# Kernel tuning notes

Measured on AMD Instinct MI355X. Metric: run time of the kernel, lower is better.

The kernel has to match this reference:

```python
"""Hybrid decoder block: parallel head groups (forgetting attention + chunked causal
spatial-gating MLP) sharing one combined input projection and one output projection,
followed by a dense squared-ReLU channel MLP, pre-RMSNorm everywhere, final RMSNorm.

Inputs:  x (BATCH, SEQ, D_MODEL) float32, per-layer parameters stacked on a leading DEPTH axis.
Output:  (BATCH, SEQ, D_MODEL)
"""
import jax, jax.numpy as jnp
from jax import lax
import numpy as np

D_MODEL = 2048
BATCH = 4
SEQ = 4096
DEPTH = 1

HEAD_DIM = 128
D_ATTN = D_MODEL // 2
N_ATTN_HEADS = D_ATTN // HEAD_DIM
D_GMLP = D_MODEL - D_ATTN
N_GMLP_HEADS = D_GMLP // HEAD_DIM
D_MIX = D_ATTN + D_GMLP
CHUNK = 128
Q_BLOCK = 128
D_FF = 4 * D_MODEL
EPS = 1e-6


def rmsnorm(x, g):
    xf = x.astype(jnp.float32)
    y = xf * lax.rsqrt(jnp.mean(xf * xf, axis=-1, keepdims=True) + EPS)
    return (y * g.astype(jnp.float32)).astype(x.dtype)


def layernorm(x, g, b):
    xf = x.astype(jnp.float32)
    mu = jnp.mean(xf, axis=-1, keepdims=True)
    xc = xf - mu
    y = xc * lax.rsqrt(jnp.mean(xc * xc, axis=-1, keepdims=True) + EPS)
    return (y * g.astype(jnp.float32) + b.astype(jnp.float32)).astype(x.dtype)


def forgetting_attention(q, k, v, log_f):
    """q,k,v: (B,S,H,D); log_f: (B,S,H) float32 log forget gates.
    logit[t,s] = q_t.k_s/sqrt(D) + F[t] - F[s], F = cumsum(log f); causal."""
    B, S, H, D = q.shape
    nb = S // Q_BLOCK
    scale = 1.0 / np.sqrt(D).astype(np.float32)
    F = jnp.cumsum(log_f, axis=1).transpose(0, 2, 1)
    q_blocks = q.reshape(B, nb, Q_BLOCK, H, D).transpose(1, 0, 2, 3, 4)
    F_blocks = F.reshape(B, H, nb, Q_BLOCK).transpose(2, 0, 1, 3)
    k_pos = jnp.arange(S)

    def one_block(args):
        qi, Fq, i = args
        s = jnp.einsum('bqhd,bkhd->bhqk', qi, k, preferred_element_type=jnp.float32) * scale
        s = s + Fq[..., :, None] - F[:, :, None, :]
        q_pos = i * Q_BLOCK + jnp.arange(Q_BLOCK)
        causal = k_pos[None, :] <= q_pos[:, None]
        s = jnp.where(causal[None, None], s, -jnp.inf)
        p = jax.nn.softmax(s, axis=-1)
        return jnp.einsum('bhqk,bkhd->bqhd', p.astype(v.dtype), v)

    out = lax.map(one_block, (q_blocks, F_blocks, jnp.arange(nb)))
    return out.transpose(1, 0, 2, 3, 4).reshape(B, S, H * D)


def chunked_spatial_gating(zu, zv, ln_g, ln_b, w_s, b_s):
    """gMLP spatial gating unit, multi-head, within chunks of CHUNK positions.
    zu, zv: (B,S,D_GMLP); w_s: (H,C,C) masked lower-triangular; b_s: (H,C)."""
    B, S, _ = zu.shape
    nc = S // CHUNK
    u = jax.nn.gelu(zu)
    v = layernorm(jax.nn.gelu(zv), ln_g, ln_b)
    v = v.reshape(B, nc, CHUNK, N_GMLP_HEADS, HEAD_DIM)
    w_causal = jnp.tril(w_s)
    mix = jnp.einsum('hts,bcshd->bcthd', w_causal.astype(v.dtype), v)
    mix = mix + b_s.T[None, None, :, :, None]
    out = u.reshape(B, nc, CHUNK, N_GMLP_HEADS, HEAD_DIM) * mix
    return out.reshape(B, S, D_GMLP)


def setup_inputs(seed: int = 0) -> dict:
    key = jax.random.key(seed)
    ks = jax.random.split(key, 20)
    L = DEPTH
    nrm = jax.random.normal
    x = nrm(ks[0], (BATCH, SEQ, D_MODEL), jnp.float32)
    norm_mix_g = 1.0 + 0.02 * nrm(ks[1], (L, D_MODEL), jnp.float32)
    w_qkv = nrm(ks[2], (L, D_MODEL, 3 * D_ATTN), jnp.float32) * D_MODEL ** -0.5
    w_f = nrm(ks[3], (L, D_MODEL, N_ATTN_HEADS), jnp.float32) * 0.1 * D_MODEL ** -0.5
    w_g = nrm(ks[4], (L, D_MODEL, 2 * D_GMLP), jnp.float32) * D_MODEL ** -0.5
    w_in = jnp.concatenate([w_qkv, w_f, w_g], axis=-1)
    b_f = jax.random.uniform(ks[5], (L, N_ATTN_HEADS), jnp.float32, 1.0, 5.0)
    gmlp_ln_g = 1.0 + 0.02 * nrm(ks[6], (L, D_GMLP), jnp.float32)
    gmlp_ln_b = 0.02 * nrm(ks[7], (L, D_GMLP), jnp.float32)
    w_s = nrm(ks[8], (L, N_GMLP_HEADS, CHUNK, CHUNK), jnp.float32) * CHUNK ** -0.5
    b_s = 1.0 + 0.1 * nrm(ks[9], (L, N_GMLP_HEADS, CHUNK), jnp.float32)
    attn_out_g = 1.0 + 0.02 * nrm(ks[10], (L, D_ATTN), jnp.float32)
    gmlp_out_g = 1.0 + 0.02 * nrm(ks[11], (L, D_GMLP), jnp.float32)
    w_out = nrm(ks[12], (L, D_MIX, D_MODEL), jnp.float32) * D_MIX ** -0.5
    norm_ffn_g = 1.0 + 0.02 * nrm(ks[13], (L, D_MODEL), jnp.float32)
    w_ff1 = nrm(ks[14], (L, D_MODEL, D_FF), jnp.float32) * D_MODEL ** -0.5
    w_ff2 = nrm(ks[15], (L, D_FF, D_MODEL), jnp.float32) * D_FF ** -0.5
    norm_final_g = 1.0 + 0.02 * nrm(ks[16], (D_MODEL,), jnp.float32)
    return {"x": x, "norm_mix_g": norm_mix_g, "w_in": w_in, "b_f": b_f,
            "gmlp_ln_g": gmlp_ln_g, "gmlp_ln_b": gmlp_ln_b, "w_s": w_s, "b_s": b_s,
            "attn_out_g": attn_out_g, "gmlp_out_g": gmlp_out_g, "w_out": w_out,
            "norm_ffn_g": norm_ffn_g, "w_ff1": w_ff1, "w_ff2": w_ff2,
            "norm_final_g": norm_final_g}


def reference(x, norm_mix_g, w_in, b_f, gmlp_ln_g, gmlp_ln_b, w_s, b_s,
              attn_out_g, gmlp_out_g, w_out, norm_ffn_g, w_ff1, w_ff2, norm_final_g):
    B, S, _ = x.shape
    for l in range(DEPTH):
        h = rmsnorm(x, norm_mix_g[l])
        z = jnp.einsum('bsd,de->bse', h, w_in[l])
        o1 = D_ATTN; o2 = 2 * D_ATTN; o3 = 3 * D_ATTN; o4 = o3 + N_ATTN_HEADS
        q = z[..., :o1].reshape(B, S, N_ATTN_HEADS, HEAD_DIM)
        k = z[..., o1:o2].reshape(B, S, N_ATTN_HEADS, HEAD_DIM)
        v = z[..., o2:o3].reshape(B, S, N_ATTN_HEADS, HEAD_DIM)
        log_f = jax.nn.log_sigmoid(z[..., o3:o4].astype(jnp.float32) + b_f[l].astype(jnp.float32))
        zu = z[..., o4:o4 + D_GMLP]
        zv = z[..., o4 + D_GMLP:]
        attn = forgetting_attention(q, k, v, log_f)
        gm = chunked_spatial_gating(zu, zv, gmlp_ln_g[l], gmlp_ln_b[l], w_s[l], b_s[l])
        merged = jnp.concatenate([rmsnorm(attn, attn_out_g[l]),
                                  rmsnorm(gm, gmlp_out_g[l])], axis=-1)
        x = x + jnp.einsum('bse,ed->bsd', merged, w_out[l])
        h2 = rmsnorm(x, norm_ffn_g[l])
        a = jax.nn.relu(jnp.einsum('bsd,df->bsf', h2, w_ff1[l]))
        x = x + jnp.einsum('bsf,fd->bsd', a * a, w_ff2[l])
    return rmsnorm(x, norm_final_g)
```

## Files before the change

### kernel.hip

```cpp
#include <hip/hip_runtime.h>
#include <hip/hip_cooperative_groups.h>
#include <hip/hip_bf16.h>
#include <cstdio>
#include <cstdint>
#include <cmath>
namespace pg8 {
#define PG8_LAS __attribute__((address_space(3)))
typedef unsigned short bf16_t;
typedef short bf16x8 __attribute__((ext_vector_type(8)));
typedef float f32x4 __attribute__((ext_vector_type(4)));
typedef unsigned u32x4 __attribute__((ext_vector_type(4)));
constexpr int BM = 256, BK = 64, HALF = 128, HTB = HALF * BK * 2  , STAGE_BYTES = 8 * HTB, NXCD = 8, WGM = 4;

__host__ __device__ __forceinline__ int lds_byte(int r, int c) { const int st = (r >> 4) * 2 + (c >> 5), rr = r & 15, cc = c & 31, ob = rr * 64 + cc * 2; return st * 1024 + (ob ^ (((ob >> 9) & 1) << 5)); }
__host__ __device__ __forceinline__ void stage_rc(int b, int& R, int& C) { const int st = b / 1024, sb = b % 1024, swz = sb ^ (((sb >> 9) & 1) << 5); R = (st >> 1) * 16 + swz / 64; C = (st & 1) * 32 + (swz % 64) / 2; }
__host__ __device__ __forceinline__ int perm32(int rho) { const int n = rho >> 4, i = rho & 15; return 8 * (i >> 2) + 4 * n + (i & 3); }

struct Unit { int pm, pn; };
struct Gemm { const bf16_t* A; const bf16_t* Bt; int M, N, K; };

struct StaticOrder {
    int nM, nN, nwg, G, c;
    __host__ __device__ void init(int M, int N, int G_, int c_) { nM = M / BM; nN = N / BM; nwg = nM * nN; G = G_; c = c_; }
    __host__ __device__ bool next(int i, Unit& u) const {
        const long L = (long)i * G + c; if (L >= nwg) return false;
        int wgid = (int)L; { const int q = nwg / NXCD, r = nwg % NXCD, xcd = wgid % NXCD, off = wgid / NXCD; wgid = (xcd < r ? xcd * (q + 1) : r * (q + 1) + (xcd - r) * q) + off; }
        const int nig = WGM * nN, gid = wgid / nig, fm = gid * WGM, gsz = (nM - fm) < WGM ? (nM - fm) : WGM;
        u.pm = fm + ((wgid % nig) % gsz); u.pn = (wgid % nig) / gsz; return true;
    }
    __device__ __forceinline__ void a_ready(const Unit&) const {}
    __device__ __forceinline__ void done(const Unit&) const {}
};

__device__ __forceinline__ unsigned cvt_pk_bf16(float lo, float hi) { unsigned r; asm volatile("v_cvt_pk_bf16_f32 %0, %1, %2" : "=v"(r) : "v"(lo), "v"(hi)); return r; }
typedef float f32x2 __attribute__((ext_vector_type(2)));
typedef unsigned u32x2 __attribute__((ext_vector_type(2)));
__device__ __forceinline__ float gelu_tanh(float v) {
    const float t = v * (1.0f + 0.044715f * v * v);
    const float e = __builtin_amdgcn_exp2f(-2.302208198f * t);
    return v * __builtin_amdgcn_rcpf(1.0f + e);
}
constexpr int SEQ_ = 4096, NH_ = 8;
struct EpiIn {
    static constexpr bool PERM = true, AFTER_DRAIN = false, MIDHOOK = false;
    bf16_t* Q; bf16_t* Kk; bf16_t* V; bf16_t* U; bf16_t* Y; float* lnst;
    __device__ __forceinline__ void operator()(const f32x4 (&acc)[2][2][4][2], const Unit& u, int wr, int wc, int fr, int fq) const {
        const int grp = u.pn >> 2, sub = u.pn & 3;
        const int row0 = u.pm * BM + wr * 64 + fr;
        if (grp < 3) {
            bf16_t* base = Q + (size_t)grp * (size_t)(16u << 20);
#pragma unroll
            for (int ai = 0; ai < 2; ++ai)
#pragma unroll
                for (int m = 0; m < 4; ++m) { const int row = row0 + ai * HALF + m * 16; const int b = row / SEQ_, s = row % SEQ_;
#pragma unroll
                    for (int bj = 0; bj < 2; ++bj) { const int head = sub * 2 + bj;
                        bf16_t* p = base + ((size_t)(b * NH_ + head) * SEQ_ + s) * 128 + wc * 32 + 8 * fq;
                        const f32x4 v0 = acc[ai][bj][m][0], v1 = acc[ai][bj][m][1];
                        u32x4 w; w.x = cvt_pk_bf16(v0[0], v0[1]); w.y = cvt_pk_bf16(v0[2], v0[3]); w.z = cvt_pk_bf16(v1[0], v1[1]); w.w = cvt_pk_bf16(v1[2], v1[3]);
                        *(u32x4*)p = w; } }
        } else {
            bf16_t* base = Q + (size_t)grp * (size_t)(16u << 20);
#pragma unroll
            for (int ai = 0; ai < 2; ++ai)
#pragma unroll
                for (int m = 0; m < 4; ++m) { const int row = row0 + ai * HALF + m * 16;
                    bf16_t* rowp = base + (size_t)row * 1024 + sub * 256 + wc * 32 + 8 * fq;
                    float s1 = 0.f, s2 = 0.f;
#pragma unroll
                    for (int bj = 0; bj < 2; ++bj) { const f32x4 v0 = acc[ai][bj][m][0], v1 = acc[ai][bj][m][1];
                        u32x4 w; w.x = cvt_pk_bf16(gelu_tanh(v0[0]), gelu_tanh(v0[1])); w.y = cvt_pk_bf16(gelu_tanh(v0[2]), gelu_tanh(v0[3]));
                        w.z = cvt_pk_bf16(gelu_tanh(v1[0]), gelu_tanh(v1[1])); w.w = cvt_pk_bf16(gelu_tanh(v1[2]), gelu_tanh(v1[3]));
                        *(u32x4*)(rowp + bj * HALF) = w;
                        if (grp == 4) {
#pragma unroll
                            for (int e = 0; e < 4; ++e) { const float lo = __uint_as_float(w[e] << 16), hi = __uint_as_float(w[e] & 0xffff0000u); s1 += lo + hi; s2 += lo * lo + hi * hi; } } }
                    if (grp == 4) { s1 += __shfl_xor(s1, 16); s1 += __shfl_xor(s1, 32); s2 += __shfl_xor(s2, 16); s2 += __shfl_xor(s2, 32);
                        if (fq == 0) *(f32x2*)(lnst + ((size_t)row * 16 + sub * 4 + wc) * 2) = (f32x2){s1, s2}; } }
        }
    }
};
struct EpiRes {
    static constexpr bool PERM = true, AFTER_DRAIN = false, MIDHOOK = true;
    const float* X; bf16_t* X1b; const PG8_LAS f32x2* tab;
    __device__ __forceinline__ void mid(f32x4 (&acc)[2][2][4][2], int ui, int wr, int fr) const {
#pragma unroll
        for (int ai = 0; ai < 2; ++ai)
#pragma unroll
            for (int m = 0; m < 4; ++m) { const float ratio = tab[ui * BM + ai * HALF + wr * 64 + m * 16 + fr].x;
#pragma unroll
                for (int bj = 0; bj < 2; ++bj)
#pragma unroll
                    for (int n = 0; n < 2; ++n) acc[ai][bj][m][n] = acc[ai][bj][m][n] * ratio; }
    }
    __device__ __forceinline__ void operator()(const f32x4 (&acc)[2][2][4][2], const Unit& u, int ui, int wr, int wc, int fr, int fq) const {
        const int row0 = u.pm * BM + wr * 64 + fr, col0 = u.pn * BM + wc * 32 + 8 * fq;
#pragma unroll
        for (int ai = 0; ai < 2; ++ai)
#pragma unroll
            for (int m = 0; m < 4; ++m) { const size_t off = (size_t)(row0 + ai * HALF + m * 16) * 2048 + col0; const float rsg = tab[ui * BM + ai * HALF + wr * 64 + m * 16 + fr].y;
#pragma unroll
                for (int bj = 0; bj < 2; ++bj) { const f32x4 o0 = *(const f32x4*)(X + off + bj * HALF) + acc[ai][bj][m][0] * rsg, o1 = *(const f32x4*)(X + off + bj * HALF + 4) + acc[ai][bj][m][1] * rsg;
                    u32x4 w; w.x = cvt_pk_bf16(o0[0], o0[1]); w.y = cvt_pk_bf16(o0[2], o0[3]); w.z = cvt_pk_bf16(o1[0], o1[1]); w.w = cvt_pk_bf16(o1[2], o1[3]);
                    *(u32x4*)(X1b + off + bj * HALF) = w; } }
    }
};
struct EpiRelu2 {
    static constexpr bool PERM = true, AFTER_DRAIN = false, MIDHOOK = false;
    bf16_t* O; int ldc;
    __device__ __forceinline__ void operator()(const f32x4 (&acc)[2][2][4][2], const Unit& u, int wr, int wc, int fr, int fq) const {
        const int row0 = u.pm * BM + wr * 64 + fr, col0 = u.pn * BM + wc * 32 + 8 * fq;
#pragma unroll
        for (int ai = 0; ai < 2; ++ai)
#pragma unroll
            for (int m = 0; m < 4; ++m) { bf16_t* rowp = O + (size_t)(row0 + ai * HALF + m * 16) * ldc + col0;
#pragma unroll
                for (int bj = 0; bj < 2; ++bj) { f32x4 v0 = acc[ai][bj][m][0], v1 = acc[ai][bj][m][1];
#pragma unroll
                    for (int e = 0; e < 4; ++e) { const float a = fmaxf(v0[e], 0.f), b = fmaxf(v1[e], 0.f); v0[e] = a * a; v1[e] = b * b; }
                    u32x4 w; w.x = cvt_pk_bf16(v0[0], v0[1]); w.y = cvt_pk_bf16(v0[2], v0[3]); w.z = cvt_pk_bf16(v1[0], v1[1]); w.w = cvt_pk_bf16(v1[2], v1[3]);
                    *(u32x4*)(rowp + bj * HALF) = w; } }
    }
};
struct EpiY16 {
    static constexpr bool PERM = true, AFTER_DRAIN = false, MIDHOOK = false;
    bf16_t* Yo;
    __device__ __forceinline__ void operator()(const f32x4 (&acc)[2][2][4][2], const Unit& u, int wr, int wc, int fr, int fq) const {
        const int row0 = u.pm * BM + wr * 64 + fr, col0 = u.pn * BM + wc * 32 + 8 * fq;
#pragma unroll
        for (int ai = 0; ai < 2; ++ai)
#pragma unroll
            for (int m = 0; m < 4; ++m) { bf16_t* rowp = Yo + (size_t)(row0 + ai * HALF + m * 16) * 2048 + col0;
#pragma unroll
                for (int bj = 0; bj < 2; ++bj) { const f32x4 v0 = acc[ai][bj][m][0], v1 = acc[ai][bj][m][1];
                    u32x4 w; w.x = cvt_pk_bf16(v0[0], v0[1]); w.y = cvt_pk_bf16(v0[2], v0[3]); w.z = cvt_pk_bf16(v1[0], v1[1]); w.w = cvt_pk_bf16(v1[2], v1[3]);
                    *(u32x4*)(rowp + bj * HALF) = w; } }
    }
};

template <class Epi, class Sched, bool ALIGN_EPI = false, bool SP2 = false>
__device__ __forceinline__ void gemm_phase(PG8_LAS unsigned char* lds, const Gemm g, const Sched& S, const Epi& E, const int tid) {
    const int wid = __builtin_amdgcn_readfirstlane(tid >> 6), lane = tid & 63, wr = wid >> 2, wc = wid & 3, fr = lane & 15, fq = lane >> 4;
    const int K = g.K, nt = K / BK;
    unsigned voffA[2], voffB[2];
#pragma unroll
    for (int i = 0; i < 2; ++i) { int R, C; stage_rc(tid * 16 + i * 8192, R, C); const int Rb = Epi::PERM ? ((R & ~31) + perm32(R & 31)) : R;
        voffA[i] = (unsigned)(R * K + C) * 2u; voffB[i] = (unsigned)(Rb * K + C) * 2u; }
    const size_t kstep = (size_t)(BK * 2);
    const size_t hstep = (size_t)HALF * K * 2;
    const size_t tstep = 2 * hstep;
    const unsigned ldsw = (unsigned)wid * 1024u;
    const int aoff = lds_byte(wr * 64 + fr, fq * 8), boff = lds_byte(wc * 32 + fr, fq * 8);
#define PG8_SA(b, h) (((b) * 2 + (h)) * HTB)
#define PG8_SB(b, h) ((4 + (b) * 2 + (h)) * HTB)
#define PG8_STAGE(bufoff, gbase, voff) do { _Pragma("unroll") for (int _i = 0; _i < 2; ++_i) \
        __builtin_amdgcn_global_load_lds((const unsigned*)((const char*)(gbase) + (voff)[_i]), (PG8_LAS unsigned*)(lds + (bufoff) + ldsw + _i * 8192), 16, 0, 0); } while (0)
#define PG8_LDA(dst, b, h) do { _Pragma("unroll") for (int m = 0; m < 4; ++m) _Pragma("unroll") for (int k = 0; k < 2; ++k) dst[m][k] = *(const PG8_LAS bf16x8*)(lds + PG8_SA(b, h) + aoff + m * 2048 + k * 1024); } while (0)
#define PG8_LDB(dst, b, h) do { _Pragma("unroll") for (int n = 0; n < 2; ++n) _Pragma("unroll") for (int k = 0; k < 2; ++k) dst[n][k] = *(const PG8_LAS bf16x8*)(lds + PG8_SB(b, h) + boff + n * 2048 + k * 1024); } while (0)
#define PG8_MMA(ai, bj, At, Bt) do { __builtin_amdgcn_s_setprio(1); _Pragma("unroll") for (int m = 0; m < 4; ++m) _Pragma("unroll") for (int n = 0; n < 2; ++n) _Pragma("unroll") for (int k = 0; k < 2; ++k) \
        acc[ai][bj][m][n] = __builtin_amdgcn_mfma_f32_16x16x32_bf16(Bt[n][k], At[m][k], acc[ai][bj][m][n], 0, 0, 0); __builtin_amdgcn_s_setprio(0); } while (0)
#define PG8_WAIT_V(n) asm volatile("s_waitcnt vmcnt(" #n ")" ::: "memory")
#define PG8_WAIT_L(n) asm volatile("s_waitcnt lgkmcnt(" #n ")" ::: "memory")
#define PG8_BAR __builtin_amdgcn_s_barrier()
#define PG8_SCHED __builtin_amdgcn_sched_barrier(0)
    Unit cur, nxt; int ui = 0;
    if (!S.next(0, cur)) return;
    f32x4 acc[2][2][4][2];
#pragma unroll
    for (int a = 0; a < 2; ++a)
#pragma unroll
        for (int b = 0; b < 2; ++b)
#pragma unroll
            for (int m = 0; m < 4; ++m)
#pragma unroll
                for (int n = 0; n < 2; ++n) acc[a][b][m][n] = (f32x4){0.f, 0.f, 0.f, 0.f};
    bf16x8 At[4][2], B0[2][2], B1[2][2];
// ... 240 lines not shown
        HALF_STEP(pA0, pA1, mnA, alA, pB0, pB1, alB, t + 1, 0, 1, 1);
    }
    SBAR(); qkt<1>(pB0, pB1, K_lds, r32, hi, S.qr, bl + KBASE(NT - 1)); SBAR();
    const int kbn = ((nxt.P0 + QB - 1) / KVBLK) * KVBLK;
    SLOAD2(nxt.K, kbn); SBAR();
#pragma unroll
    for (int d0 = 0; d0 < 8; ++d0) S.qr[d0] = load8(nxt.Q + (size_t)(wid * QBLK + r32) * D + d0 * 16 + hi * 8);
    SBAR();
    finishSM(pA0, pA1, alA, l_reg, pa0, pa1, pa2, pa3); SBAR();
    pv_tile<0>(o, vb0, pa0, pa1, pa2, pa3);
    MASKT(pB0, pB1, NT - 1); partialSM(pB0, pB1, m_reg, mnB, alB); __syncthreads(); RESC(alB);
    finishSM(pB0, pB1, alB, l_reg, pa0, pa1, pa2, pa3); SBAR(); pv_tile<1>(o, vb0, pa0, pa1, pa2, pa3);
    SBAR(); VMWN(8); SWRITE_K(0); SBAR(); SLOAD2(nxt.V, kbn); SBAR();
    if (hi == 0) li_l[r32] = l_reg; asm volatile("s_waitcnt lgkmcnt(0)" ::: "memory");
    float rli[16];
#pragma unroll
    for (int r = 0; r < 16; ++r) rli[r] = __builtin_amdgcn_rcpf(li_l[crow(r, hi)]);
    char* Owb = (char*)(cur.O + (size_t)(wid * QBLK) * OP); char* ssb = (char*)(cur.SS + (size_t)(wid * QBLK) * 8);
    const unsigned olane = (unsigned)((4 * hi) * OP + r32) * 2u, slane = (unsigned)(4 * hi * 8) * 4u;
#pragma unroll
    for (int r = 0; r < 16; ++r) { const int rc = (r & 3) + 8 * (r >> 2); float sq = 0.f;
#pragma unroll
        for (int d0 = 0; d0 < 4; ++d0) { const float v = o[d0][r] * rli[r];
            const float vn = __shfl_xor(v, 1); const unsigned w = cvtpk(v, vn); const float vr = __uint_as_float(w << 16); sq += vr * vr;
            if ((r32 & 1) == 0) *(unsigned*)(Owb + (size_t)(rc * OP + d0 * 32) * 2 + olane) = w; }
        sq += __shfl_xor(sq, 1); sq += __shfl_xor(sq, 2); sq += __shfl_xor(sq, 4); sq += __shfl_xor(sq, 8); sq += __shfl_xor(sq, 16);
        if (r32 == 0) *(float*)(ssb + (size_t)(rc * 8) * 4 + slane) = sq;
        asm volatile("" ::: "memory"); }
    bias_to_lds(nxt.NB, lds, par ^ 1, tid);
    __syncthreads();
#undef RESC
#undef KBASE
#undef MASKT
#undef HALF_STEP
}
}
namespace cg = cooperative_groups;
constexpr int NWAVES = 8;
constexpr int BATCH = 4, SEQ = 4096, DM = 2048, NH = 8, HD = 128, DA = 1024, DG = 1024, DFF = 8192, NIN = 5128, NIN2 = 5120, CHUNK = 128;
constexpr int M = BATCH * SEQ;
constexpr float EPS = 1e-6f;
constexpr size_t MiB = 1u << 20;
constexpr size_t WS_SSA = 1 * MiB, WS_SSG = 2 * MiB;
constexpr size_t WS_LF = 4 * MiB, WS_NB = 5 * MiB, WS_WSB = 6 * MiB, WS_LNST = 8 * MiB;
constexpr size_t WS_W1 = 12 * MiB, WS_WO = 32 * MiB, WS_WF1 = 40 * MiB, WS_X1B = 72 * MiB;
constexpr size_t WS_Y16 = 8 * MiB;
constexpr size_t WS_WF2 = 136 * MiB;
constexpr size_t WS_HID = 168 * MiB;
constexpr size_t WS_XN = 168 * MiB, WS_Q = 232 * MiB, WS_K = 264 * MiB, WS_V = 296 * MiB, WS_U = 328 * MiB, WS_YG = 360 * MiB, WS_ATT = 392 * MiB, WS_GM = 424 * MiB, WS_END = 456 * MiB;
constexpr int LDS_BYTES = 147456;
#define LAS __attribute__((address_space(3)))
typedef unsigned short bf16;
typedef unsigned v4u __attribute__((ext_vector_type(4)));
typedef unsigned v2u __attribute__((ext_vector_type(2)));
typedef float f32x4 __attribute__((ext_vector_type(4)));
typedef float f32x2 __attribute__((ext_vector_type(2)));
typedef short bf16x8 __attribute__((ext_vector_type(8)));
#define LDS_WAIT() asm volatile("s_waitcnt lgkmcnt(0)" ::: "memory")
__device__ __forceinline__ unsigned f2bf(float f) { unsigned u = __builtin_bit_cast(unsigned, f); return (u + 0x7fffu + ((u >> 16) & 1u)) >> 16; }
__device__ __forceinline__ unsigned pk2(float lo, float hi) { return f2bf(lo) | (f2bf(hi) << 16); }
__device__ __forceinline__ float bf_lo(unsigned w) { return __uint_as_float(w << 16); }
__device__ __forceinline__ float bf_hi(unsigned w) { return __uint_as_float(w & 0xffff0000u); }
__device__ __forceinline__ float wave_sum(float v) {
#pragma unroll
    for (int o = 1; o < 64; o <<= 1) v += __shfl_xor(v, o);
    return v;
}
__device__ __forceinline__ void p0_transpose_item(const float* W, int ldw, int K, int nblk, bf16* WT, int row_off, const float* gk, LAS float* scr, int item, int lane) {
    const int kb = item / nblk, nb = item % nblk, k0 = 64 * kb, n0 = 64 * nb;
    const int r = lane >> 4, c = lane & 15;
    f32x4 v[16];
#pragma unroll
    for (int i = 0; i < 16; ++i) v[i] = *(const f32x4*)(W + (size_t)(k0 + 4 * i + r) * ldw + n0 + 4 * c);
#pragma unroll
    for (int i = 0; i < 16; ++i) { const int k = 4 * i + r; f32x4 t = v[i]; if (gk) t = t * gk[k0 + k];
        *(LAS f32x4*)(scr + k * 64 + ((4 * c) ^ (((k >> 3) & 7) << 2))) = t; }
    LDS_WAIT(); asm volatile("" ::: "memory");
    const int nrow = lane >> 3, kc = lane & 7;
#pragma unroll
    for (int j = 0; j < 8; ++j) { const int n = 8 * j + nrow; const LAS float* sp = scr + (8 * kc) * 64 + (n ^ (kc << 2));
        v4u o; o.x = pk2(sp[0 * 64], sp[1 * 64]); o.y = pk2(sp[2 * 64], sp[3 * 64]); o.z = pk2(sp[4 * 64], sp[5 * 64]); o.w = pk2(sp[6 * 64], sp[7 * 64]);
        *(v4u*)(WT + (size_t)(row_off + n0 + n) * K + k0 + 8 * kc) = o; }
    LDS_WAIT(); asm volatile("" ::: "memory");
}

#define XB_TMO      128
#define XB_XCNT(j)  (256  + 64 * (j))
#define XB_XSUB(j)  (1280 + 64 * (j))
#define XB_XGEN(j)  (2304 + 64 * (j))
#define XB_TOP      3328
#define XB_TOPGEN   3392
#define XCD_BAR_WORDS 3456
#define XB_SPIN_CAP (1u << 18)

__device__ __forceinline__ unsigned xb_ld(unsigned* p)              { return __hip_atomic_load(p, __ATOMIC_RELAXED, __HIP_MEMORY_SCOPE_AGENT); }
__device__ __forceinline__ unsigned xb_add(unsigned* p, unsigned v) { return __hip_atomic_fetch_add(p, v, __ATOMIC_RELAXED, __HIP_MEMORY_SCOPE_AGENT); }
__device__ __forceinline__ unsigned xb_xcc_id() { return (unsigned)__builtin_amdgcn_s_getreg((3 << 11) | 20) & 0xFu; }
#define XB_SPIN(cond, bar) do { unsigned _sp = 0; while (cond) { __builtin_amdgcn_s_sleep(1); \
    if ((++_sp & 255u) == 0u) { if (xb_ld(&(bar)[XB_TMO])) break; if (_sp > XB_SPIN_CAP) { atomicAdd(&(bar)[XB_TMO], 1u); break; } } } } while (0)

struct XcdBarrier {
    unsigned* bar; unsigned x;
    volatile LAS unsigned* st;
};

__device__ __forceinline__ XcdBarrier xcd_barrier_post(unsigned* bar, volatile LAS unsigned* st, const int tid) {
    XcdBarrier b; b.bar = bar; b.x = xb_xcc_id(); b.st = st;
    if (tid == 0) (void)xb_add(&bar[XB_XCNT(b.x)], 1u);
    return b;
}
__device__ __forceinline__ void xcd_barrier_complete(unsigned* bar, unsigned x, unsigned& nloc, unsigned& nx) {
    const unsigned G = gridDim.x * gridDim.y * gridDim.z;
    unsigned sum, cnt, mine, sp = 0u;
    for (;;) {
        sum = 0u; cnt = 0u; mine = 0u;
#pragma unroll
        for (unsigned j = 0; j < 16; ++j) { const unsigned c = xb_ld(&bar[XB_XCNT(j)]); sum += c; cnt += (c > 0u) ? 1u : 0u; mine = (j == x) ? c : mine; }
        if (sum == G) break;
        __builtin_amdgcn_s_sleep(1);
        if ((++sp & 255u) == 0u) { if (xb_ld(&bar[XB_TMO])) break; if (sp > XB_SPIN_CAP) { atomicAdd(&bar[XB_TMO], 1u); break; } }
    }
    nloc = mine > 0u ? mine : 1u; nx = cnt > 0u ? cnt : 1u;
}

__device__ __forceinline__ void xcd_barrier(const XcdBarrier& b, const int tid) {
    asm volatile("s_waitcnt vmcnt(0)" ::: "memory");
    __syncthreads();
    if (tid == 0) {
        unsigned* bar = b.bar;
        __builtin_amdgcn_s_waitcnt(0);
        unsigned nloc = b.st[0], nx = b.st[1];
        if (nloc == 0u) { xcd_barrier_complete(bar, b.x, nloc, nx); b.st[0] = nloc; b.st[1] = nx; }
        const unsigned old = xb_add(&bar[XB_XSUB(b.x)], 1u);
        const unsigned gen = old / nloc;
        if (old + 1u == (gen + 1u) * nloc) {
            __builtin_amdgcn_fence(__ATOMIC_RELEASE, "agent");
            asm volatile("s_waitcnt vmcnt(0)" ::: "memory");
            const unsigned og = xb_add(&bar[XB_TOP], 1u);
            const unsigned tg = og / nx;
            if (og + 1u == (tg + 1u) * nx) xb_add(&bar[XB_TOPGEN], 1u);
            else XB_SPIN(xb_ld(&bar[XB_TOPGEN]) == tg, bar);
            __builtin_amdgcn_fence(__ATOMIC_ACQUIRE, "agent");
            xb_add(&bar[XB_XGEN(b.x)], 1u);
            asm volatile("s_waitcnt vmcnt(0)" ::: "memory");
        } else {
            XB_SPIN(xb_ld(&bar[XB_XGEN(b.x)]) == gen, bar);
            __builtin_amdgcn_fence(__ATOMIC_ACQUIRE, "agent");
            asm volatile("s_waitcnt vmcnt(0)" ::: "memory");
        }
    }
    __syncthreads();
}

struct Args { const float* in[15]; float* out; unsigned char* ws; };
__device__ __forceinline__ int lane_id_fresh() { int z = 0; asm volatile("" : "+v"(z)); return __builtin_amdgcn_mbcnt_hi(~0u, __builtin_amdgcn_mbcnt_lo(~0u, z)); }
__device__ __forceinline__ att::BlockRef mk_block_ref(int LL, int ps, const bf16* Qb, const bf16* Kb, const bf16* Vb, bf16* MG, const float* NB, float* SSA) {
    constexpr int NQB = SEQ / 256, NX = NQB / 2;
    const int bh = LL / NX, xx = LL % NX, qb = ps ? NQB - 1 - xx : xx, b = bh / NH, h = bh % NH; att::BlockRef r;
    r.Q = (const att::bf16*)Qb + ((size_t)bh * SEQ + (size_t)qb * 256) * HD; r.K = (const att::bf16*)Kb + (size_t)bh * SEQ * HD; r.V = (const att::bf16*)Vb + (size_t)bh * SEQ * HD;
    const size_t row0 = (size_t)b * SEQ + (size_t)qb * 256;
    r.O = (att::bf16*)MG + row0 * DM + h * HD; r.NB = NB + (size_t)bh * SEQ; r.SS = SSA + row0 * 8 + h; r.P0 = qb * 256; return r;
}

__global__ void __launch_bounds__(NWAVES * 64, 2) mk_fwd(Args args) {
    extern __shared__ __attribute__((aligned(16))) unsigned char lds[];
    cg::grid_group grid = cg::this_grid();
    LAS unsigned char* ldsl = (LAS unsigned char*)lds;
    const int wave = __builtin_amdgcn_readfirstlane((int)threadIdx.x >> 6);
#define FRESH_TID const int lane = lane_id_fresh(), tid = wave * 64 + lane; (void)tid
    const int G = gridDim.x; const int bx = blockIdx.x; const int vcu = (G % 8 == 0) ? (bx % 8) * (G / 8) + bx / 8 : bx;
    volatile LAS unsigned* bst = (volatile LAS unsigned*)(ldsl + 131072 + 64);
    if (threadIdx.x == 0) { bst[0] = 0u; bst[1] = 0u; }
    typedef const __attribute__((address_space(4))) Args* ArgP;
#define SEAM() do { FRESH_TID; xcd_barrier(xbar, tid); } while (0)
    ArgP ap = (ArgP)__builtin_amdgcn_kernarg_segment_ptr();
#define PHASE_ARGS FRESH_TID; ArgP A_ = ap; asm volatile("" : "+s"(A_)); unsigned char* ws = A_->ws; (void)ws
#define INP(i) (A_->in[i])
    const int gw = vcu * NWAVES + wave, NGW = G * NWAVES;
    if (ap->ws == nullptr) { grid.sync(); return; }
    XcdBarrier xbar; { FRESH_TID; xbar = xcd_barrier_post((unsigned*)ap->ws, bst, tid); }

#ifndef REPS
#define REPS 0x1111111111ull
#endif
#define REP(k) for (int rep_ = 0; rep_ < (int)((REPS >> (4 * (k))) & 15); ++rep_)
    REP(0) {
        PHASE_ARGS; const float* x = INP(0); const float* g_mix = INP(1); const float* w_in = INP(2); const float* b_f = INP(3); const float* w_s = INP(6); const float* g_att = INP(8); const float* g_gm = INP(9); const float* w_out = INP(10); const float* g_ffn = INP(11); const float* w_ff1 = INP(12); const float* w_ff2 = INP(13);
        bf16* W1t = (bf16*)(ws + WS_W1); bf16* WOt = (bf16*)(ws + WS_WO); bf16* WF1t = (bf16*)(ws + WS_WF1); bf16* WF2t = (bf16*)(ws + WS_WF2); bf16* WSB = (bf16*)(ws + WS_WSB); bf16* XN = (bf16*)(ws + WS_XN); float* LF = (float*)(ws + WS_LF);
        LAS float* scr = (LAS float*)(ldsl + wave * 16384);
        constexpr int I_A = 32 * 48, I_B = 32 * 32, I_O = 32 * 32, I_1 = 32 * 128, I_2 = 128 * 32, NITEMS = I_A + I_B + I_O + I_1 + I_2;
        for (int it = gw; it < NITEMS; it += NGW) {
            int r = it;
            if (r < I_A) { p0_transpose_item(w_in, NIN, DM, 48, W1t, 0, nullptr, scr, r, lane); continue; } r -= I_A;
            if (r < I_B) { p0_transpose_item(w_in + 3080, NIN, DM, 32, W1t, 3072, nullptr, scr, r, lane); continue; } r -= I_B;
            if (r < I_O) { p0_transpose_item(w_out, DM, DM, 32, WOt, 0, (r / 32) * 64 < DA ? g_att : g_gm - DA, scr, r, lane); continue; } r -= I_O;
            if (r < I_1) { p0_transpose_item(w_ff1, DFF, DM, 128, WF1t, 0, g_ffn, scr, r, lane); continue; } r -= I_1;
            p0_transpose_item(w_ff2, DM, DFF, 32, WF2t, 0, nullptr, scr, r, lane);
        }
        for (int i = bx * 512 + tid; i < 8 * 128 * 128 / 8; i += G * 512) { const int e0 = i * 8, t = (e0 >> 7) & 127, s0 = e0 & 127;
            const f32x4 a = *(const f32x4*)(w_s + e0), b = *(const f32x4*)(w_s + e0 + 4); float v[8] = {a[0], a[1], a[2], a[3], b[0], b[1], b[2], b[3]};
#pragma unroll
            for (int e = 0; e < 8; ++e) if (s0 + e > t) v[e] = 0.f;
            v4u o; o.x = pk2(v[0], v[1]); o.y = pk2(v[2], v[3]); o.z = pk2(v[4], v[5]); o.w = pk2(v[6], v[7]); *(v4u*)(WSB + e0) = o; }
        __syncthreads();
        LAS f32x4* WF = (LAS f32x4*)ldsl;
        for (int k = tid; k < DM; k += 512) { const f32x4 a = *(const f32x4*)(w_in + (size_t)k * NIN + 3072), b = *(const f32x4*)(w_in + (size_t)k * NIN + 3076);
            const int q4 = k >> 2, i = k & 3, j = q4 >> 6, l = q4 & 63; WF[((j * 4 + i) * 2 + 0) * 64 + l] = a; WF[((j * 4 + i) * 2 + 1) * 64 + l] = b; }
        __syncthreads();
        f32x4 gv[8];
#pragma unroll
        for (int j = 0; j < 8; ++j) gv[j] = *((const f32x4*)g_mix + lane + 64 * j);
        f32x4 nx[8];
#pragma unroll
        for (int j = 0; j < 8; ++j) nx[j] = *((const f32x4*)(x + (size_t)gw * DM) + lane + 64 * j);
        for (int m = gw; m < M; m += NGW) {
            asm volatile("" ::: "memory");
            f32x4 v[8]; float s = 0.f;
#pragma unroll
            for (int j = 0; j < 8; ++j) { v[j] = nx[j]; s += (v[j][0] * v[j][0] + v[j][1] * v[j][1]) + (v[j][2] * v[j][2] + v[j][3] * v[j][3]); }
            if (m + NGW < M) {
#pragma unroll
                for (int j = 0; j < 8; ++j) nx[j] = *((const f32x4*)(x + (size_t)(m + NGW) * DM) + lane + 64 * j); }
            const float rs = 1.0f / sqrtf(wave_sum(s) * (1.f / DM) + EPS);
            unsigned long long* o8 = (unsigned long long*)(XN + (size_t)m * DM) + lane;
            float zf[8] = {0.f, 0.f, 0.f, 0.f, 0.f, 0.f, 0.f, 0.f};
#pragma unroll
            for (int j = 0; j < 8; ++j) { v[j] = v[j] * rs * gv[j];
                o8[64 * j] = (unsigned long long)pk2(v[j][0], v[j][1]) | ((unsigned long long)pk2(v[j][2], v[j][3]) << 32);
#pragma unroll
                for (int i = 0; i < 4; ++i) { const f32x4 wa = WF[((j * 4 + i) * 2 + 0) * 64 + lane], wb = WF[((j * 4 + i) * 2 + 1) * 64 + lane]; const float hv = v[j][i];
                    zf[0] += hv * wa[0]; zf[1] += hv * wa[1]; zf[2] += hv * wa[2]; zf[3] += hv * wa[3]; zf[4] += hv * wb[0]; zf[5] += hv * wb[1]; zf[6] += hv * wb[2]; zf[7] += hv * wb[3]; } }
            float mine = 0.f;
#pragma unroll
            for (int h = 0; h < 8; ++h) { const float t = wave_sum(zf[h]); if (lane == h) mine = t; }
            if (lane < 8) { const float a = mine + b_f[lane]; const float lf = fminf(a, 0.f) - log1pf(expf(-fabsf(a)));
                const int b = m / SEQ, sidx = m % SEQ; LF[(size_t)(b * NH + lane) * SEQ + sidx] = lf; }
        }
    }
    SEAM();

    REP(1) if (bx < BATCH * NH && wave == 0) {
        PHASE_ARGS; float* LF = (float*)(ws + WS_LF); float* NB = (float*)(ws + WS_NB);
        const float* src = LF + (size_t)bx * SEQ + lane * 64; float* dst = NB + (size_t)bx * SEQ + lane * 64;
        float tot = 0.f;
#pragma unroll
        for (int i = 0; i < 16; ++i) { const f32x4 a = *(const f32x4*)(src + 4 * i); tot += (a[0] + a[1]) + (a[2] + a[3]); }
        float incl = tot;
#pragma unroll
        for (int o = 1; o < 64; o <<= 1) { const float t = __shfl_up(incl, o); if (lane >= o) incl += t; }
        float run = incl - tot;
        const float c = -11.313708498984761f;
#pragma unroll
        for (int i = 0; i < 16; ++i) { const f32x4 a = *(const f32x4*)(src + 4 * i); f32x4 r; run += a[0]; r[0] = run * c; run += a[1]; r[1] = run * c; run += a[2]; r[2] = run * c; run += a[3]; r[3] = run * c; *(f32x4*)(dst + 4 * i) = r; }
    }
    REP(2) {
        PHASE_ARGS; bf16* XN = (bf16*)(ws + WS_XN); bf16* W1t = (bf16*)(ws + WS_W1); bf16* Qb = (bf16*)(ws + WS_Q); bf16* Kb = (bf16*)(ws + WS_K); bf16* Vb = (bf16*)(ws + WS_V); bf16* Ub = (bf16*)(ws + WS_U); bf16* Yb = (bf16*)(ws + WS_YG); float* LNST = (float*)(ws + WS_LNST);
        pg8::Gemm g{XN, W1t, M, NIN2, DM}; pg8::StaticOrder S; S.init(M, NIN2, G, bx);
        pg8::EpiIn E{Qb, Kb, Vb, Ub, Yb, LNST};
        pg8::gemm_phase<pg8::EpiIn, pg8::StaticOrder, true, true>(ldsl, g, S, E, tid);
    }
    SEAM();

    {
        PHASE_ARGS; const float* ln_g = INP(4); const float* ln_b = INP(5); const float* b_s = INP(7);
        bf16* Qb = (bf16*)(ws + WS_Q); bf16* Kb = (bf16*)(ws + WS_K); bf16* Vb = (bf16*)(ws + WS_V); bf16* Ub = (bf16*)(ws + WS_U); bf16* Yb = (bf16*)(ws + WS_YG); bf16* MG = (bf16*)(ws + WS_XN);
        float* NB = (float*)(ws + WS_NB); float* LNST = (float*)(ws + WS_LNST); bf16* WSB = (bf16*)(ws + WS_WSB); float* SSA = (float*)(ws + WS_SSA); float* SSG = (float*)(ws + WS_SSG);
        char* shm = (char*)lds;
        constexpr int NQB = SEQ / 256, NX = NQB / 2, TOTAL = BATCH * NH * NX;
#ifndef ATT_DUP
#define ATT_DUP 1
#endif
#ifndef SYNC_DUP
#define SYNC_DUP 0
#endif
        for (int sd_ = 0; sd_ < SYNC_DUP; ++sd_) SEAM();
        REP(4) {
            const int r32 = lane & 31, hi = lane >> 5, rg = wave & 3, dh = wave >> 2;
            float* st = (float*)(shm + att::OFF_WS);
            char* V_lds = shm;
            const int vb0 = (int)(uintptr_t)V_lds + att::v_rd_base(lane);
            const int sr = tid >> 4, sc = (tid & 15) * 8;
#ifndef GM_DUP
#define GM_DUP 1
#endif
            constexpr int NUNITS = (M / CHUNK) * NH * GM_DUP;
            int hprev = -1;
            bf16x8 pw[8];
            v4u yv[4]; f32x4 sv[2]; unsigned uv[16];
            const unsigned ulane = (unsigned)((4 * hi) * DG + 2 * r32) * 2u, olane = (unsigned)((4 * hi) * DM + 2 * r32) * 2u;
#define GM_LOAD_Y(un) do { const int ch_ = ((un) >> 3) % (M / CHUNK), h_ = (un) & 7; const size_t m_ = (size_t)ch_ * CHUNK;                     \
                _Pragma("unroll") for (int q = 0; q < 4; ++q) yv[q] = *(const v4u*)(Yb + (m_ + q * 32 + sr) * DG + h_ * HD + sc);          \
                const f32x4* p_ = (const f32x4*)(LNST + (m_ + (tid >> 2)) * 32) + 2 * (tid & 3); sv[0] = p_[0]; sv[1] = p_[1]; } while (0)
#define GM_LOAD_U(un) do { const int ch_ = ((un) >> 3) % (M / CHUNK), h_ = (un) & 7; const char* ub_ = (const char*)(Ub + ((size_t)ch_ * CHUNK + rg * 32) * DG + h_ * HD + dh * 64);   \
                _Pragma("unroll") for (int r = 0; r < 16; ++r) { const int rc_ = (r & 3) + 8 * (r >> 2); uv[r] = *(const unsigned*)(ub_ + (size_t)(rc_ * DG) * 2 + ulane); } } while (0)
            int unit = vcu;
            if (unit < NUNITS) { GM_LOAD_Y(unit); GM_LOAD_U(unit); }
            for (; unit < NUNITS; unit += G) {
                const int ch = (unit >> 3) % (M / CHUNK), h = unit & 7; const size_t m0 = (size_t)ch * CHUNK;
                if (h != hprev) { hprev = h;
                    const bf16* wrow = WSB + ((size_t)h * CHUNK + rg * 32 + r32) * CHUNK + 8 * hi;
#pragma unroll
                    for (int i = 0; i < 8; ++i) pw[i] = *(const bf16x8*)(wrow + 16 * i); }
                const f32x4 g0 = *(const f32x4*)(ln_g + h * HD + sc), g1 = *(const f32x4*)(ln_g + h * HD + sc + 4), c0 = *(const f32x4*)(ln_b + h * HD + sc), c1 = *(const f32x4*)(ln_b + h * HD + sc + 4);
                { float s1 = (sv[0][0] + sv[0][2]) + (sv[1][0] + sv[1][2]), s2 = (sv[0][1] + sv[0][3]) + (sv[1][1] + sv[1][3]);
                  s1 += __shfl_xor(s1, 1); s1 += __shfl_xor(s1, 2); s2 += __shfl_xor(s2, 1); s2 += __shfl_xor(s2, 2);
                  if ((tid & 3) == 0) { const float mu = s1 * (1.f / DG), var = fmaxf(s2 * (1.f / DG) - mu * mu, 0.f); st[2 * (tid >> 2)] = mu; st[2 * (tid >> 2) + 1] = 1.0f / sqrtf(var + EPS); } }
                __syncthreads();
                { const int cpos = ((sc >> 6) * 2) * 32 + ((sc & 63) >> 1);
#pragma unroll
                  for (int q = 0; q < 4; ++q) { const int key = q * 32 + sr;
                    const v4u w = yv[q]; const float mu = st[2 * key], rsd = st[2 * key + 1];
                    const float e0 = (bf_lo(w.x) - mu) * rsd * g0[0] + c0[0], e1 = (bf_hi(w.x) - mu) * rsd * g0[1] + c0[1], e2 = (bf_lo(w.y) - mu) * rsd * g0[2] + c0[2], e3 = (bf_hi(w.y) - mu) * rsd * g0[3] + c0[3];
                    const float e4 = (bf_lo(w.z) - mu) * rsd * g1[0] + c1[0], e5 = (bf_hi(w.z) - mu) * rsd * g1[1] + c1[1], e6 = (bf_lo(w.w) - mu) * rsd * g1[2] + c1[2], e7 = (bf_hi(w.w) - mu) * rsd * g1[3] + c1[3];
                    char* vt = V_lds + (q >> 1) * att::SHM_V; const int krow = (q & 1) * 32 + sr;
                    *(v2u*)(vt + att::v_st(krow, cpos)) = (v2u){pk2(e0, e2), pk2(e4, e6)};
                    *(v2u*)(vt + att::v_st(krow, cpos + 32)) = (v2u){pk2(e1, e3), pk2(e5, e7)}; } }
                att::f32x16 o2[2];
                { const char* bb = (const char*)(b_s + h * CHUNK + rg * 32);
#pragma unroll
                  for (int g = 0; g < 4; ++g) { const f32x4 bv = *(const f32x4*)(bb + (size_t)(8 * g) * 4 + (unsigned)(4 * hi) * 4u);
#pragma unroll
                      for (int i = 0; i < 4; ++i) { o2[0][4 * g + i] = bv[i]; o2[1][4 * g + i] = bv[i]; } } }
                __syncthreads();
                const int nu = unit + G;
                if (nu < NUNITS) GM_LOAD_Y(nu);
                if (dh == 0) att::pv_half<0, 0>(o2, vb0, pw[0], pw[1], pw[2], pw[3]); else att::pv_half<0, 2>(o2, vb0, pw[0], pw[1], pw[2], pw[3]);
                if (rg >= 2) { if (dh == 0) att::pv_half<1, 0>(o2, vb0, pw[4], pw[5], pw[6], pw[7]); else att::pv_half<1, 2>(o2, vb0, pw[4], pw[5], pw[6], pw[7]); }
                char* ob = (char*)(MG + (m0 + rg * 32) * DM + DA + h * HD + dh * 64); char* sb = (char*)(SSG + (m0 + rg * 32) * 16 + h * 2 + dh);
                float sqv[16];
#pragma unroll
                for (int r = 0; r < 16; ++r) { const int rc = (r & 3) + 8 * (r >> 2);
                    const float v0 = bf_lo(uv[r]) * o2[0][r], v1 = bf_hi(uv[r]) * o2[1][r];
                    const unsigned w = att::cvtpk(v0, v1); const float r0 = bf_lo(w), r1 = bf_hi(w); sqv[r] = r0 * r0 + r1 * r1;
                    *(unsigned*)(ob + (size_t)(rc * DM) * 2 + olane) = w; }
                if (nu < NUNITS) GM_LOAD_U(nu);
                { const float tot = att::rowsum16(sqv, r32); const int rr = r32 >> 1;
                  if ((r32 & 1) == 0) *(float*)(sb + (size_t)(((rr & 3) + 8 * (rr >> 2)) * 16) * 4 + (unsigned)(4 * hi * 16) * 4u) = tot; }
                __syncthreads();
            }
#undef GM_LOAD_Y
#undef GM_LOAD_U
        }
        __syncthreads();
        if (vcu < TOTAL) {
            int L = vcu, pass = 0, par = 0;
#define mkref(LL, ps) mk_block_ref((LL) % TOTAL, (ps), Qb, Kb, Vb, MG, NB, SSA)
            att::BlockRef cur = mkref(L, 0);
            att::Seam S;
            att::prime(cur, shm, S, tid);
            for (;;) {
                const bool more_pass = pass == 0, more_item = L + G < TOTAL * ATT_DUP, last = !more_pass && !more_item;
                int passn = pass + 1, Ln = L;
                if (!more_pass) { passn = 0; Ln = more_item ? L + G : L; }
                const att::BlockRef nxt = last ? cur : mkref(Ln, passn);
                att::block(cur, nxt, shm, S, par, tid);
                if (last) break;
                cur = nxt; pass = passn; L = Ln; par ^= 1;
            }
        }
    }
    SEAM();

    REP(6) {
        PHASE_ARGS; const float* x = INP(0); bf16* XN = (bf16*)(ws + WS_XN); bf16* WOt = (bf16*)(ws + WS_WO); bf16* X1B = (bf16*)(ws + WS_X1B); const float* SSA = (const float*)(ws + WS_SSA); const float* SSG = (const float*)(ws + WS_SSG);
        pg8::Gemm g{XN, WOt, M, DM, DM}; pg8::StaticOrder S; S.init(M, DM, G, bx);
        LAS f32x2* tab = (LAS f32x2*)(ldsl + 131072 + 256);
        { pg8::Unit uu; int nun = 0; while (nun < 7 && S.next(nun, uu)) ++nun;
          for (int idx = tid; idx < nun * 256; idx += 512) { S.next(idx >> 8, uu); const size_t row = (size_t)uu.pm * 256 + (idx & 255);
              const f32x4 a0 = *(const f32x4*)(SSA + row * 8), a1 = *(const f32x4*)(SSA + row * 8 + 4);
              const f32x4 q0 = *(const f32x4*)(SSG + row * 16), q1 = *(const f32x4*)(SSG + row * 16 + 4), q2 = *(const f32x4*)(SSG + row * 16 + 8), q3 = *(const f32x4*)(SSG + row * 16 + 12);
              const float sa = ((a0[0] + a0[1]) + (a0[2] + a0[3])) + ((a1[0] + a1[1]) + (a1[2] + a1[3]));
              const float sg = (((q0[0] + q0[1]) + (q0[2] + q0[3])) + ((q1[0] + q1[1]) + (q1[2] + q1[3]))) + (((q2[0] + q2[1]) + (q2[2] + q2[3])) + ((q3[0] + q3[1]) + (q3[2] + q3[3])));
              const float rsa = 1.0f / sqrtf(sa * (1.f / 1024.f) + EPS), rsg = 1.0f / sqrtf(sg * (1.f / 1024.f) + EPS);
              tab[idx] = (f32x2){rsa / rsg, rsg}; }
          __syncthreads(); }
        pg8::EpiRes E{x, X1B, tab};
        pg8::gemm_phase<pg8::EpiRes, pg8::StaticOrder, true, true>(ldsl, g, S, E, tid);
    }
    SEAM();

    REP(7) {
        PHASE_ARGS; bf16* X1B = (bf16*)(ws + WS_X1B); bf16* WF1t = (bf16*)(ws + WS_WF1); bf16* HID = (bf16*)(ws + WS_HID);
        pg8::Gemm g{X1B, WF1t, M, DFF, DM}; pg8::StaticOrder S; S.init(M, DFF, G, bx);
        pg8::EpiRelu2 E{HID, DFF};
        pg8::gemm_phase<pg8::EpiRelu2, pg8::StaticOrder, true, true>(ldsl, g, S, E, tid);
    }
    SEAM();

    REP(8) {
        PHASE_ARGS; bf16* HID = (bf16*)(ws + WS_HID); bf16* WF2t = (bf16*)(ws + WS_WF2); bf16* Y16 = (bf16*)(ws + WS_Y16);
        pg8::Gemm g{HID, WF2t, M, DM, DFF}; pg8::StaticOrder S; S.init(M, DM, G, bx);
        pg8::EpiY16 E{Y16};
        pg8::gemm_phase<pg8::EpiY16, pg8::StaticOrder, true, true>(ldsl, g, S, E, tid);
    }
    SEAM();

    REP(9) {
        PHASE_ARGS; const float* g_fin = INP(14); const bf16* X1B = (const bf16*)(ws + WS_X1B); const bf16* Y16 = (const bf16*)(ws + WS_Y16); float* OUT = A_->out;
        for (int m = gw; m < M; m += NGW) {
            const v2u* xr = (const v2u*)(X1B + (size_t)m * DM) + lane; const v2u* yr = (const v2u*)(Y16 + (size_t)m * DM) + lane;
            f32x4 v[8], y[8]; float s = 0.f;
#pragma unroll
            for (int j = 0; j < 8; ++j) { const v2u w = xr[64 * j], wy = yr[64 * j]; y[j] = (f32x4){bf_lo(wy.x), bf_hi(wy.x), bf_lo(wy.y), bf_hi(wy.y)}; v[j] = (f32x4){bf_lo(w.x), bf_hi(w.x), bf_lo(w.y), bf_hi(w.y)}; s += (v[j][0] * v[j][0] + v[j][1] * v[j][1]) + (v[j][2] * v[j][2] + v[j][3] * v[j][3]); }
            const float r1 = 1.0f / (wave_sum(s) * (1.f / DM) + EPS);
            float s2 = 0.f;
#pragma unroll
            for (int j = 0; j < 8; ++j) { v[j] = v[j] + y[j] * r1; s2 += (v[j][0] * v[j][0] + v[j][1] * v[j][1]) + (v[j][2] * v[j][2] + v[j][3] * v[j][3]); }
            const float r2 = 1.0f / sqrtf(wave_sum(s2) * (1.f / DM) + EPS);
            f32x4* orow = (f32x4*)(OUT + (size_t)m * DM) + lane;
#pragma unroll
            for (int j = 0; j < 8; ++j) orow[64 * j] = v[j] * r2 * *((const f32x4*)g_fin + lane + 64 * j);
        }
    }
}

extern "C" void kernel_launch(void* const* d_in, const int* in_sizes, int n_in, void* d_out, int out_size, void* d_ws, size_t ws_size, hipStream_t stream) {
    static int grid = 0;
    if (grid == 0) {
        if (n_in != 15 || in_sizes[0] != M * DM || out_size != M * DM || ws_size < WS_END) { fprintf(stderr, "kernel_launch: shape/workspace mismatch (n_in %d, in0 %d, out %d, ws %zu < %zu)\n", n_in, n_in > 0 ? in_sizes[0] : -1, out_size, ws_size, (size_t)WS_END); grid = -1; return; }
        int dev = 0, cus = 0, per_cu = 0;
        hipGetDevice(&dev); hipDeviceGetAttribute(&cus, hipDeviceAttributeMultiprocessorCount, dev);
        if (hipFuncSetAttribute((const void*)mk_fwd, hipFuncAttributeMaxDynamicSharedMemorySize, LDS_BYTES) != hipSuccess) { fprintf(stderr, "kernel_launch: hipFuncSetAttribute failed\n"); grid = -1; return; }
        if (hipOccupancyMaxActiveBlocksPerMultiprocessor(&per_cu, (const void*)mk_fwd, NWAVES * 64, LDS_BYTES) != hipSuccess || per_cu < 1) { fprintf(stderr, "kernel_launch: occupancy query says %d\n", per_cu); per_cu = 1; }
        (void)hipGetLastError();
        grid = cus * per_cu;
    }
    if (grid < 0) return;
    if (hipMemsetAsync(d_ws, 0, 16384, stream) != hipSuccess) { fprintf(stderr, "kernel_launch: hipMemsetAsync of the barrier words failed\n"); return; }
    Args a{};
    for (int i = 0; i < 15; ++i) a.in[i] = (const float*)d_in[i];
    a.out = (float*)d_out; a.ws = (unsigned char*)d_ws;
    void* kargs[] = {&a};
    hipError_t e = hipLaunchCooperativeKernel((const void*)mk_fwd, dim3(grid), dim3(NWAVES * 64), kargs, LDS_BYTES, stream);
    if (e != hipSuccess) fprintf(stderr, "cooperative launch failed: %s (grid %d)\n", hipGetErrorString(e), grid);
}
```

Measured before the change: 1.546 ms.

## Tune per-GEMM group width, parallelize cumsum, and XCD-map final norm rows

```diff
diff --git a/kernel.hip b/kernel.hip
--- a/kernel.hip
+++ b/kernel.hip
@@ -10,7 +10,7 @@
 typedef short bf16x8 __attribute__((ext_vector_type(8)));
 typedef float f32x4 __attribute__((ext_vector_type(4)));
 typedef unsigned u32x4 __attribute__((ext_vector_type(4)));
-constexpr int BM = 256, BK = 64, HALF = 128, HTB = HALF * BK * 2  , STAGE_BYTES = 8 * HTB, NXCD = 8, WGM = 4;
+constexpr int BM = 256, BK = 64, HALF = 128, HTB = HALF * BK * 2  , STAGE_BYTES = 8 * HTB, NXCD = 8;
 
 __host__ __device__ __forceinline__ int lds_byte(int r, int c) { const int st = (r >> 4) * 2 + (c >> 5), rr = r & 15, cc = c & 31, ob = rr * 64 + cc * 2; return st * 1024 + (ob ^ (((ob >> 9) & 1) << 5)); }
 __host__ __device__ __forceinline__ void stage_rc(int b, int& R, int& C) { const int st = b / 1024, sb = b % 1024, swz = sb ^ (((sb >> 9) & 1) << 5); R = (st >> 1) * 16 + swz / 64; C = (st & 1) * 32 + (swz % 64) / 2; }
@@ -20,8 +20,8 @@
 struct Gemm { const bf16_t* A; const bf16_t* Bt; int M, N, K; };
 
 struct StaticOrder {
-    int nM, nN, nwg, G, c;
-    __host__ __device__ void init(int M, int N, int G_, int c_) { nM = M / BM; nN = N / BM; nwg = nM * nN; G = G_; c = c_; }
+    int nM, nN, nwg, G, c, WGM;
+    __host__ __device__ void init(int M, int N, int G_, int c_, int wgm) { nM = M / BM; nN = N / BM; nwg = nM * nN; G = G_; c = c_; WGM = wgm; }
     __host__ __device__ bool next(int i, Unit& u) const {
         const long L = (long)i * G + c; if (L >= nwg) return false;
         int wgid = (int)L; { const int q = nwg / NXCD, r = nwg % NXCD, xcd = wgid % NXCD, off = wgid / NXCD; wgid = (xcd < r ? xcd * (q + 1) : r * (q + 1) + (xcd - r) * q) + off; }
@@ -568,6 +568,10 @@
     __syncthreads();
 }
 
+#define WGM_P1 8
+#define WGM_P3 4
+#define WGM_P4 4
+#define WGM_P5 4
 struct Args { const float* in[15]; float* out; unsigned char* ws; };
 __device__ __forceinline__ int lane_id_fresh() { int z = 0; asm volatile("" : "+v"(z)); return __builtin_amdgcn_mbcnt_hi(~0u, __builtin_amdgcn_mbcnt_lo(~0u, z)); }
 __device__ __forceinline__ att::BlockRef mk_block_ref(int LL, int ps, const bf16* Qb, const bf16* Kb, const bf16* Vb, bf16* MG, const float* NB, float* SSA) {
@@ -655,23 +659,28 @@
     }
     SEAM();
 
-    REP(1) if (bx < BATCH * NH && wave == 0) {
+    REP(1) if (bx < BATCH * NH) {
         PHASE_ARGS; float* LF = (float*)(ws + WS_LF); float* NB = (float*)(ws + WS_NB);
-        const float* src = LF + (size_t)bx * SEQ + lane * 64; float* dst = NB + (size_t)bx * SEQ + lane * 64;
-        float tot = 0.f;
-#pragma unroll
-        for (int i = 0; i < 16; ++i) { const f32x4 a = *(const f32x4*)(src + 4 * i); tot += (a[0] + a[1]) + (a[2] + a[3]); }
-        float incl = tot;
+        const float* src = LF + (size_t)bx * SEQ + wave * 512 + lane * 8; float* dst = NB + (size_t)bx * SEQ + wave * 512 + lane * 8;
+        const f32x4 a = *(const f32x4*)src, b = *(const f32x4*)(src + 4);
+        float p[8]; p[0] = a[0]; p[1] = p[0] + a[1]; p[2] = p[1] + a[2]; p[3] = p[2] + a[3]; p[4] = p[3] + b[0]; p[5] = p[4] + b[1]; p[6] = p[5] + b[2]; p[7] = p[6] + b[3];
+        float incl = p[7];
 #pragma unroll
         for (int o = 1; o < 64; o <<= 1) { const float t = __shfl_up(incl, o); if (lane >= o) incl += t; }
-        float run = incl - tot;
+        LAS float* wt = (LAS float*)ldsl;
+        if (lane == 63) wt[wave] = incl;
+        __syncthreads();
+        float off = incl - p[7];
+#pragma unroll
+        for (int w = 0; w < NWAVES - 1; ++w) if (w < wave) off += wt[w];
         const float c = -11.313708498984761f;
-#pragma unroll
-        for (int i = 0; i < 16; ++i) { const f32x4 a = *(const f32x4*)(src + 4 * i); f32x4 r; run += a[0]; r[0] = run * c; run += a[1]; r[1] = run * c; run += a[2]; r[2] = run * c; run += a[3]; r[3] = run * c; *(f32x4*)(dst + 4 * i) = r; }
+        *(f32x4*)dst = (f32x4){(off + p[0]) * c, (off + p[1]) * c, (off + p[2]) * c, (off + p[3]) * c};
+        *(f32x4*)(dst + 4) = (f32x4){(off + p[4]) * c, (off + p[5]) * c, (off + p[6]) * c, (off + p[7]) * c};
+        __syncthreads();
     }
     REP(2) {
         PHASE_ARGS; bf16* XN = (bf16*)(ws + WS_XN); bf16* W1t = (bf16*)(ws + WS_W1); bf16* Qb = (bf16*)(ws + WS_Q); bf16* Kb = (bf16*)(ws + WS_K); bf16* Vb = (bf16*)(ws + WS_V); bf16* Ub = (bf16*)(ws + WS_U); bf16* Yb = (bf16*)(ws + WS_YG); float* LNST = (float*)(ws + WS_LNST);
-        pg8::Gemm g{XN, W1t, M, NIN2, DM}; pg8::StaticOrder S; S.init(M, NIN2, G, bx);
+        pg8::Gemm g{XN, W1t, M, NIN2, DM}; pg8::StaticOrder S; S.init(M, NIN2, G, bx, WGM_P1);
         pg8::EpiIn E{Qb, Kb, Vb, Ub, Yb, LNST};
         pg8::gemm_phase<pg8::EpiIn, pg8::StaticOrder, true, true>(ldsl, g, S, E, tid);
     }
@@ -779,7 +788,7 @@
 
     REP(6) {
         PHASE_ARGS; const float* x = INP(0); bf16* XN = (bf16*)(ws + WS_XN); bf16* WOt = (bf16*)(ws + WS_WO); bf16* X1B = (bf16*)(ws + WS_X1B); const float* SSA = (const float*)(ws + WS_SSA); const float* SSG = (const float*)(ws + WS_SSG);
-        pg8::Gemm g{XN, WOt, M, DM, DM}; pg8::StaticOrder S; S.init(M, DM, G, bx);
+        pg8::Gemm g{XN, WOt, M, DM, DM}; pg8::StaticOrder S; S.init(M, DM, G, bx, WGM_P3);
         LAS f32x2* tab = (LAS f32x2*)(ldsl + 131072 + 256);
         { pg8::Unit uu; int nun = 0; while (nun < 7 && S.next(nun, uu)) ++nun;
           for (int idx = tid; idx < nun * 256; idx += 512) { S.next(idx >> 8, uu); const size_t row = (size_t)uu.pm * 256 + (idx & 255);
@@ -797,7 +806,7 @@
 
     REP(7) {
         PHASE_ARGS; bf16* X1B = (bf16*)(ws + WS_X1B); bf16* WF1t = (bf16*)(ws + WS_WF1); bf16* HID = (bf16*)(ws + WS_HID);
-        pg8::Gemm g{X1B, WF1t, M, DFF, DM}; pg8::StaticOrder S; S.init(M, DFF, G, bx);
+        pg8::Gemm g{X1B, WF1t, M, DFF, DM}; pg8::StaticOrder S; S.init(M, DFF, G, bx, WGM_P4);
         pg8::EpiRelu2 E{HID, DFF};
         pg8::gemm_phase<pg8::EpiRelu2, pg8::StaticOrder, true, true>(ldsl, g, S, E, tid);
     }
@@ -805,7 +814,7 @@
 
     REP(8) {
         PHASE_ARGS; bf16* HID = (bf16*)(ws + WS_HID); bf16* WF2t = (bf16*)(ws + WS_WF2); bf16* Y16 = (bf16*)(ws + WS_Y16);
-        pg8::Gemm g{HID, WF2t, M, DM, DFF}; pg8::StaticOrder S; S.init(M, DM, G, bx);
+        pg8::Gemm g{HID, WF2t, M, DM, DFF}; pg8::StaticOrder S; S.init(M, DM, G, bx, WGM_P5);
         pg8::EpiY16 E{Y16};
         pg8::gemm_phase<pg8::EpiY16, pg8::StaticOrder, true, true>(ldsl, g, S, E, tid);
     }
@@ -813,7 +822,10 @@
 
     REP(9) {
         PHASE_ARGS; const float* g_fin = INP(14); const bf16* X1B = (const bf16*)(ws + WS_X1B); const bf16* Y16 = (const bf16*)(ws + WS_Y16); float* OUT = A_->out;
-        for (int m = gw; m < M; m += NGW) {
+        const bool xmap = (G % 8 == 0) && ((M / 8) % ((G / 8) * NWAVES) == 0); const int wpx = (G / 8) * NWAVES, nit = xmap ? (M / 8) / wpx : (M + NGW - 1) / NGW;
+        for (int it = 0; it < nit; ++it) {
+            const int m = xmap ? (vcu / (G / 8)) * (M / 8) + (nit - 1 - it) * wpx + (vcu % (G / 8)) * NWAVES + wave : gw + it * NGW;
+            if (m >= M) break;
             const v2u* xr = (const v2u*)(X1B + (size_t)m * DM) + lane; const v2u* yr = (const v2u*)(Y16 + (size_t)m * DM) + lane;
             f32x4 v[8], y[8]; float s = 0.f;
 #pragma unroll
```

Result: no change. 1.540 ms (-0.4%).
